# Kernel tuning notes

Measured on AMD Instinct MI355X. Metric: run time of the kernel, lower is better.

## Reference

```python
"""Hybrid decoder trunk: DEPTH layers, each with a macaron pair of half-step SwiGLU FFNs around one parallel-branch token-mixing sub-layer.

The token-mixing sub-layer runs four causal mixers side by side on the same normalised input:
  A: forgetting attention (FoX), 4 heads.
  B: short gated convolution (LFM2 style, width 3).
  C: Conformer convolution module (GLU, depthwise width 31, LayerNorm, swish).
  D: sliding-window GQA, window 128, with attention sinks and a T5 relative bias.
All four take their inputs from one combined input projection. Each branch is projected to D_MODEL, gated per channel by a sigmoid, summed, and passed through one output projection.
Every sub-layer uses sandwich RMSNorm. A per-layer input embedding is added after the second FFN.

Inputs:
  x: (BATCH, SEQ, D_MODEL)
  p: (DEPTH, BATCH, SEQ, 256)
Output: (BATCH, SEQ, D_MODEL)
"""
import math
import jax, jax.numpy as jnp
from jax import lax

D_MODEL = 1024
BATCH = 32
SEQ = 2048
DEPTH = 4

HEAD_DIM = 64
A_HEADS = 4
A_WIDTH = A_HEADS * HEAD_DIM
B_WIDTH = 256
SHORT_CONV = 3
C_WIDTH = 256
CONF_CONV = 31
D_Q_HEADS = 8
D_KV_HEADS = 2
D_GROUP = D_Q_HEADS // D_KV_HEADS
D_WIDTH = D_Q_HEADS * HEAD_DIM
D_KV_WIDTH = D_KV_HEADS * HEAD_DIM
WINDOW = 128
Q_BLOCK = 128
N_BRANCH = 4
REL_BUCKETS = 32
REL_MAX_DIST = 128
PLE_DIM = 256
D_FF = 2816
EPS = 1e-6
NEG_INF = -1e30

A_QKV_END = 3 * A_WIDTH
A_F_END = A_QKV_END + A_HEADS
B_END = A_F_END + 3 * B_WIDTH
C_END = B_END + 2 * C_WIDTH
D_END = C_END + D_WIDTH + 2 * D_KV_WIDTH
N_IN = D_END + N_BRANCH * D_MODEL


def rms_norm(x, g):
    xf = x.astype(jnp.float32)
    y = xf * lax.rsqrt(jnp.mean(xf * xf, axis=-1, keepdims=True) + EPS)
    return (y * g.astype(jnp.float32)).astype(x.dtype)


def layer_norm(x, g, b):
    xf = x.astype(jnp.float32)
    mu = jnp.mean(xf, axis=-1, keepdims=True)
    xc = xf - mu
    y = xc * lax.rsqrt(jnp.mean(xc * xc, axis=-1, keepdims=True) + EPS)
    return (y * g.astype(jnp.float32) + b.astype(jnp.float32)).astype(x.dtype)


def swiglu_ffn(x, w_gu, w_down):
    gate, up = jnp.split(x @ w_gu, 2, axis=-1)
    return (jax.nn.silu(gate) * up) @ w_down


def causal_depthwise_conv(x, w):
    K, C = w.shape
    return lax.conv_general_dilated(
        x, w[:, None, :].astype(x.dtype), window_strides=(1,), padding=[(K - 1, 0)],
        dimension_numbers=('NWC', 'WIO', 'NWC'), feature_group_count=C)


def t5_causal_bucket(dist):
    max_exact = REL_BUCKETS // 2
    large = max_exact + (jnp.log(jnp.maximum(dist, 1).astype(jnp.float32) / max_exact)
                         / math.log(REL_MAX_DIST / max_exact)
                         * (REL_BUCKETS - max_exact)).astype(jnp.int32)
    large = jnp.minimum(large, REL_BUCKETS - 1)
    return jnp.where(dist < max_exact, dist, large)


def forgetting_attention(q, k, v, log_f):
    S, d = q.shape[1], q.shape[3]
    c = jnp.transpose(jnp.cumsum(log_f, axis=1), (0, 2, 1))
    scale = d ** -0.5
    outs = []
    for blk in range(S // Q_BLOCK):
        q0 = blk * Q_BLOCK
        end = q0 + Q_BLOCK
        s = jnp.einsum('bqhd,bkhd->bhqk', q[:, q0:end], k[:, :end]).astype(jnp.float32) * scale
        decay = c[:, :, q0:end, None] - c[:, :, None, :end]
        causal = (q0 + jnp.arange(Q_BLOCK))[:, None] >= jnp.arange(end)[None, :]
        s = jnp.where(causal, s + decay, NEG_INF)
        pr = jax.nn.softmax(s, axis=-1).astype(v.dtype)
        outs.append(jnp.einsum('bhqk,bkhd->bqhd', pr, v[:, :end]))
    return jnp.concatenate(outs, axis=1)


def sliding_window_attention(q, k, v, sinks, band_bias):
    Bn, S, _, d = q.shape
    nb = S // Q_BLOCK
    qb = q.reshape(Bn, nb, Q_BLOCK, D_KV_HEADS, D_GROUP, d)

    def band(t):
        tb = t.reshape(Bn, nb, Q_BLOCK, D_KV_HEADS, d)
        prev = jnp.concatenate([jnp.zeros_like(tb[:, :1]), tb[:, :-1]], axis=1)
        return jnp.concatenate([prev, tb], axis=2)

    kb, vb = band(k), band(v)
    s = jnp.einsum('bnqkgd,bnskd->bnkgqs', qb, kb).astype(jnp.float32) * d ** -0.5
    s = s + band_bias.reshape(D_KV_HEADS, D_GROUP, Q_BLOCK, 2 * Q_BLOCK)
    kj = jnp.arange(2 * Q_BLOCK)[None, :]
    dist = jnp.arange(Q_BLOCK)[:, None] + Q_BLOCK - kj
    in_window = (dist >= 0) & (dist < WINDOW)
    key_pos = jnp.arange(nb)[:, None] * Q_BLOCK - Q_BLOCK + kj
    valid = in_window[None] & (key_pos >= 0)[:, None, :]
    s = jnp.where(valid[None, :, None, None], s, NEG_INF)
    sink = sinks.astype(jnp.float32).reshape(1, 1, D_KV_HEADS, D_GROUP, 1, 1)
    m = jnp.maximum(jnp.max(s, axis=-1, keepdims=True), sink)
    e = jnp.exp(s - m)
    pr = (e / (jnp.sum(e, axis=-1, keepdims=True) + jnp.exp(sink - m))).astype(v.dtype)
    out = jnp.einsum('bnkgqs,bnskd->bnqkgd', pr, vb)
    return out.reshape(Bn, S, D_Q_HEADS * d)


def setup_inputs(seed: int = 0) -> dict:
    key = jax.random.key(seed)
    ks = iter(jax.random.split(key, 48))

    def nrm(shape, scale):
        return scale * jax.random.normal(next(ks), shape, jnp.float32)

    def gain(shape):
        return 1.0 + nrm(shape, 0.05)

    D, F = D_MODEL, D_FF
    return {
        'x': nrm((BATCH, SEQ, D), 1.0),
        'p': nrm((DEPTH, BATCH, SEQ, PLE_DIM), 1.0),
        'ffn1_norm_pre': gain((DEPTH, D)),
        'ffn1_w_gu': nrm((DEPTH, D, 2 * F), D ** -0.5),
        'ffn1_w_down': nrm((DEPTH, F, D), F ** -0.5),
        'ffn1_norm_post': gain((DEPTH, D)),
        'mix_norm_pre': gain((DEPTH, D)),
        'w_in': nrm((DEPTH, D, N_IN), D ** -0.5),
        'b_forget': 3.0 + nrm((DEPTH, A_HEADS), 1.0),
        'b_gate': nrm((DEPTH, N_BRANCH * D), 0.1),
        'conv_short': nrm((DEPTH, SHORT_CONV, B_WIDTH), SHORT_CONV ** -0.5),
        'conv_dw': nrm((DEPTH, CONF_CONV, C_WIDTH), CONF_CONV ** -0.5),
        'conv_dw_bias': nrm((DEPTH, C_WIDTH), 0.02),
        'conv_ln_gain': gain((DEPTH, C_WIDTH)),
        'conv_ln_bias': nrm((DEPTH, C_WIDTH), 0.02),
        'attn_sinks': nrm((DEPTH, D_Q_HEADS), 0.5),
        'rel_bias': nrm((REL_BUCKETS, D_Q_HEADS), 0.5),
        'w_br_a': nrm((DEPTH, A_WIDTH, D), A_WIDTH ** -0.5),
        'w_br_b': nrm((DEPTH, B_WIDTH, D), B_WIDTH ** -0.5),
        'w_br_c': nrm((DEPTH, C_WIDTH, D), C_WIDTH ** -0.5),
        'w_br_d': nrm((DEPTH, D_WIDTH, D), D_WIDTH ** -0.5),
        'w_o': nrm((DEPTH, D, D), D ** -0.5),
        'mix_norm_post': gain((DEPTH, D)),
        'ffn2_norm_pre': gain((DEPTH, D)),
        'ffn2_w_gu': nrm((DEPTH, D, 2 * F), D ** -0.5),
        'ffn2_w_down': nrm((DEPTH, F, D), F ** -0.5),
        'ffn2_norm_post': gain((DEPTH, D)),
        'ple_norm_gate': gain((DEPTH, D)),
        'w_ple_gate': nrm((DEPTH, D, D), D ** -0.5),
        'w_ple': nrm((DEPTH, PLE_DIM, D), PLE_DIM ** -0.5),
        'ple_norm_post': gain((DEPTH, D)),
    }


def reference(x, p, ffn1_norm_pre, ffn1_w_gu, ffn1_w_down, ffn1_norm_post,
              mix_norm_pre, w_in, b_forget, b_gate, conv_short, conv_dw, conv_dw_bias,
              conv_ln_gain, conv_ln_bias, attn_sinks, rel_bias,
              w_br_a, w_br_b, w_br_c, w_br_d, w_o, mix_norm_post,
              ffn2_norm_pre, ffn2_w_gu, ffn2_w_down, ffn2_norm_post,
              ple_norm_gate, w_ple_gate, w_ple, ple_norm_post):
    Bn, S, _ = x.shape
    band_dist = jnp.maximum(jnp.arange(Q_BLOCK)[:, None] + Q_BLOCK - jnp.arange(2 * Q_BLOCK)[None, :], 0)
    band_bias = jnp.transpose(rel_bias[t5_causal_bucket(band_dist)], (2, 0, 1)).astype(jnp.float32)

    h = x
    for i in range(DEPTH):
        f1 = swiglu_ffn(rms_norm(h, ffn1_norm_pre[i]), ffn1_w_gu[i], ffn1_w_down[i])
        h = h + 0.5 * rms_norm(f1, ffn1_norm_post[i])

        u = rms_norm(h, mix_norm_pre[i])
        proj = u @ w_in[i]
        a_qkv = proj[..., :A_QKV_END]
        a_f = proj[..., A_QKV_END:A_F_END]
        b_in = proj[..., A_F_END:B_END]
        c_in = proj[..., B_END:C_END]
        d_qkv = proj[..., C_END:D_END]
        gates = proj[..., D_END:]

        qa, ka, va = [t.reshape(Bn, S, A_HEADS, HEAD_DIM) for t in jnp.split(a_qkv, 3, axis=-1)]
        log_f = jax.nn.log_sigmoid(a_f.astype(jnp.float32) + b_forget[i].astype(jnp.float32))
        ya = forgetting_attention(qa, ka, va, log_f).reshape(Bn, S, A_WIDTH)

        bg, cg, xb = jnp.split(b_in, 3, axis=-1)
        yb = bg * causal_depthwise_conv(cg * xb, conv_short[i])

        glu = c_in[..., :C_WIDTH] * jax.nn.sigmoid(c_in[..., C_WIDTH:])
        yc = causal_depthwise_conv(glu, conv_dw[i]) + conv_dw_bias[i]
        yc = jax.nn.silu(layer_norm(yc, conv_ln_gain[i], conv_ln_bias[i]))

        qd = d_qkv[..., :D_WIDTH].reshape(Bn, S, D_Q_HEADS, HEAD_DIM)
        kd = d_qkv[..., D_WIDTH:D_WIDTH + D_KV_WIDTH].reshape(Bn, S, D_KV_HEADS, HEAD_DIM)
        vd = d_qkv[..., D_WIDTH + D_KV_WIDTH:].reshape(Bn, S, D_KV_HEADS, HEAD_DIM)
        yd = sliding_window_attention(qd, kd, vd, attn_sinks[i], band_bias)

        g = jax.nn.sigmoid(gates + b_gate[i]).reshape(Bn, S, N_BRANCH, D_MODEL)
        merged = (g[..., 0, :] * (ya @ w_br_a[i]) + g[..., 1, :] * (yb @ w_br_b[i])
                  + g[..., 2, :] * (yc @ w_br_c[i]) + g[..., 3, :] * (yd @ w_br_d[i]))
        h = h + rms_norm(merged @ w_o[i], mix_norm_post[i])

        f2 = swiglu_ffn(rms_norm(h, ffn2_norm_pre[i]), ffn2_w_gu[i], ffn2_w_down[i])
        h = h + 0.5 * rms_norm(f2, ffn2_norm_post[i])

        pg = jax.nn.sigmoid(rms_norm(h, ple_norm_gate[i]) @ w_ple_gate[i])
        h = h + pg * rms_norm(p[i] @ w_ple[i], ple_norm_post[i])
    return h
```

## Files before the change

### kernel.hip

```cpp
#include <hip/hip_runtime.h>
#include <hip/hip_cooperative_groups.h>
#include <cstdio>
#include <cstdint>
#include <cmath>
namespace cg = cooperative_groups;

#ifndef MK_ONE_LAUNCH
#define MK_ONE_LAUNCH 1
#endif
namespace pg8 {
#define PG8_LAS __attribute__((address_space(3)))
typedef unsigned short bf16_t;
typedef short bf16x8 __attribute__((ext_vector_type(8)));
typedef float f32x4 __attribute__((ext_vector_type(4)));
typedef unsigned u32x4 __attribute__((ext_vector_type(4)));
typedef unsigned u32x2 __attribute__((ext_vector_type(2)));
constexpr int BM = 256, BK = 64, HALF = 128, HTB = HALF * BK * 2  , STAGE_BYTES = 8 * HTB, NXCD = 8, WGM = 8;

__host__ __device__ __forceinline__ int lds_byte(int r, int c) { const int st = (r >> 4) * 2 + (c >> 5), rr = r & 15, cc = c & 31, ob = rr * 64 + cc * 2; return st * 1024 + (ob ^ (((ob >> 9) & 1) << 5)); }
__host__ __device__ __forceinline__ void stage_rc(int b, int& R, int& C) { const int st = b / 1024, sb = b % 1024, swz = sb ^ (((sb >> 9) & 1) << 5); R = (st >> 1) * 16 + swz / 64; C = (st & 1) * 32 + (swz % 64) / 2; }
__host__ __device__ __forceinline__ int perm32(int rho) { const int n = rho >> 4, i = rho & 15; return 8 * (i >> 2) + 4 * n + (i & 3); }

struct Unit { int pm, pn; };
struct Gemm { const bf16_t* A; const bf16_t* Bt; int M, N, K; };
// ... 381 lines not shown
        if (r < I_BR) { transpose_matrix_item(brc, 256, DM, DM, 0, (bf16_t*)(ws + W_BR), YW, 512, scr, r, lane); continue; } r -= I_BR;
        if (r < I_BRD) { transpose_matrix_item(brd, 512, DM, DM, 0, (bf16_t*)(ws + W_BR), YW, 768, scr, r, lane); continue; } r -= I_BRD;
        if (r < I_SQ) { transpose_matrix_item(wo, DM, DM, DM, 0, (bf16_t*)(ws + W_O), DM, 0, scr, r, lane); continue; } r -= I_SQ;
        if (r < I_SQ) { transpose_matrix_item(wpg, DM, DM, DM, 0, (bf16_t*)(ws + W_PG), DM, 0, scr, r, lane); continue; } r -= I_SQ;
        transpose_matrix_item(wple, PLE, DM, DM, 0, (bf16_t*)(ws + W_PLE), PLE, 0, scr, r, lane);
    }
    float* af = (float*)(ws + W_AF);
    if (part != 1) for (int i = gw * 64 + lane; i < DM * 4; i += NGW * 64) af[i] = win[(size_t)(i >> 2) * NIN + 768 + (i & 3)];
}

__device__ __forceinline__ float log_sigmoid_f(float x) { return fminf(x, 0.f) - log1pf(expf(-fabsf(x))); }
typedef _Float16 h16x2 __attribute__((ext_vector_type(2)));
__device__ __forceinline__ unsigned pkh(float a, float b) { h16x2 v; v.x = (_Float16)a; v.y = (_Float16)b; return __builtin_bit_cast(unsigned, v); }
__device__ __forceinline__ float hlo(unsigned w) { return (float)__builtin_bit_cast(h16x2, w).x; }
__device__ __forceinline__ float hhi(unsigned w) { return (float)__builtin_bit_cast(h16x2, w).y; }
struct RowArgs { const float* hin32; const unsigned short* hin16; float* hout32; unsigned short* hout16; const bf16_t* F; const bf16_t* F2; const float* gpost; float scale; const float* gnext; bf16_t* U; const float* AF; const float* bforget; float* LOGF; const float* p; bf16_t* Pbf; };
struct RowRaw { f32x4 v32[2][2]; u32x4 v16[2]; u32x4 f[2]; u32x4 e[2]; f32x4 p; };
__device__ __forceinline__ void row_load(const RowArgs& R, int m, int lane, RowRaw& q) {
    const size_t off = (size_t)m * DM + 8 * lane;
    if (R.hin32) {
#pragma unroll
        for (int j = 0; j < 2; ++j) { q.v32[j][0] = __builtin_nontemporal_load((const f32x4*)(R.hin32 + off + 512 * j)); q.v32[j][1] = __builtin_nontemporal_load((const f32x4*)(R.hin32 + off + 512 * j + 4)); }
    } else {
#pragma unroll
        for (int j = 0; j < 2; ++j) q.v16[j] = __builtin_nontemporal_load((const u32x4*)(R.hin16 + off + 512 * j));
    }
    if (R.F) {
#pragma unroll
        for (int j = 0; j < 2; ++j) q.f[j] = __builtin_nontemporal_load((const u32x4*)(R.F + off + 512 * j));
    }
    if (R.F2) {
#pragma unroll
        for (int j = 0; j < 2; ++j) q.e[j] = __builtin_nontemporal_load((const u32x4*)(R.F2 + off + 512 * j));
    }
    if (R.p) q.p = __builtin_nontemporal_load((const f32x4*)(R.p + (size_t)m * PLE + 4 * lane));
}
#define UNPK_BF(dst, SRC_) do { const u32x4 t_ = (SRC_); dst[0] = bflo(t_.x); dst[1] = bfhi(t_.x); dst[2] = bflo(t_.y); dst[3] = bfhi(t_.y); dst[4] = bflo(t_.z); dst[5] = bfhi(t_.z); dst[6] = bflo(t_.w); dst[7] = bfhi(t_.w); } while (0)
__device__ __forceinline__ void row_process(const RowArgs& R, int m, int lane, const RowRaw& q, const float (&gp)[2][8], const float (&gn)[2][8], const f32x4 bf) {
    const size_t off = (size_t)m * DM + 8 * lane;
    float v[2][8];
    if (R.hin32) {
#pragma unroll
        for (int j = 0; j < 2; ++j)
#pragma unroll
            for (int e = 0; e < 4; ++e) { v[j][e] = q.v32[j][0][e]; v[j][4 + e] = q.v32[j][1][e]; }
    } else {
#pragma unroll
        for (int j = 0; j < 2; ++j) { const u32x4 w = q.v16[j]; v[j][0] = hlo(w.x); v[j][1] = hhi(w.x); v[j][2] = hlo(w.y); v[j][3] = hhi(w.y); v[j][4] = hlo(w.z); v[j][5] = hhi(w.z); v[j][6] = hlo(w.w); v[j][7] = hhi(w.w); }
    }
    if (R.F) {
        float f[2][8];
#pragma unroll
        for (int j = 0; j < 2; ++j) UNPK_BF(f[j], q.f[j]);
        if (R.F2) {
            float e[2][8]; float ss = 0.f;
#pragma unroll
            for (int j = 0; j < 2; ++j) { UNPK_BF(e[j], q.e[j]);
#pragma unroll
                for (int c = 0; c < 8; ++c) ss += e[j][c] * e[j][c]; }
            const float r = 1.0f / sqrtf(wave_sum(ss) * (1.0f / DM) + EPS);
#pragma unroll
            for (int j = 0; j < 2; ++j)
#pragma unroll
                for (int c = 0; c < 8; ++c) v[j][c] += (1.0f / (1.0f + expf(-f[j][c]))) * (e[j][c] * r * gp[j][c]);
        } else {
            float ss = 0.f;
#pragma unroll
            for (int j = 0; j < 2; ++j)
#pragma unroll
                for (int c = 0; c < 8; ++c) ss += f[j][c] * f[j][c];
            const float r = 1.0f / sqrtf(wave_sum(ss) * (1.0f / DM) + EPS);
#pragma unroll
            for (int j = 0; j < 2; ++j)
#pragma unroll
                for (int c = 0; c < 8; ++c) v[j][c] += R.scale * ((f[j][c] * r) * gp[j][c]);
        }
        if (R.hout32) {
#pragma unroll
            for (int j = 0; j < 2; ++j) { __builtin_nontemporal_store((f32x4){v[j][0], v[j][1], v[j][2], v[j][3]}, (f32x4*)(R.hout32 + off + 512 * j)); __builtin_nontemporal_store((f32x4){v[j][4], v[j][5], v[j][6], v[j][7]}, (f32x4*)(R.hout32 + off + 512 * j + 4)); }
        } else {
#pragma unroll
            for (int j = 0; j < 2; ++j) {
                u32x4 w; w.x = pkh(v[j][0], v[j][1]); w.y = pkh(v[j][2], v[j][3]); w.z = pkh(v[j][4], v[j][5]); w.w = pkh(v[j][6], v[j][7]);
                __builtin_nontemporal_store(w, (u32x4*)(R.hout16 + off + 512 * j));
                v[j][0] = hlo(w.x); v[j][1] = hhi(w.x); v[j][2] = hlo(w.y); v[j][3] = hhi(w.y); v[j][4] = hlo(w.z); v[j][5] = hhi(w.z); v[j][6] = hlo(w.w); v[j][7] = hhi(w.w);
            }
        }
    }
    if (R.gnext) {
        float ss = 0.f;
#pragma unroll
        for (int j = 0; j < 2; ++j)
#pragma unroll
            for (int c = 0; c < 8; ++c) ss += v[j][c] * v[j][c];
        const float r2 = 1.0f / sqrtf(wave_sum(ss) * (1.0f / DM) + EPS);
        float un[2][8];
#pragma unroll
        for (int j = 0; j < 2; ++j) {
#pragma unroll
            for (int c = 0; c < 8; ++c) un[j][c] = (v[j][c] * r2) * gn[j][c];
            u32x4 w; w.x = pk2(un[j][0], un[j][1]); w.y = pk2(un[j][2], un[j][3]); w.z = pk2(un[j][4], un[j][5]); w.w = pk2(un[j][6], un[j][7]);
            *(u32x4*)(R.U + off + 512 * j) = w;
        }
        if (R.AF) {
            f32x4 acc = {0.f, 0.f, 0.f, 0.f};
#pragma unroll
            for (int j = 0; j < 2; ++j)
#pragma unroll
                for (int c = 0; c < 8; ++c) acc = acc + un[j][c] * *(const f32x4*)(R.AF + (size_t)(8 * lane + 512 * j + c) * 4);
            acc[0] = wave_sum(acc[0]); acc[1] = wave_sum(acc[1]); acc[2] = wave_sum(acc[2]); acc[3] = wave_sum(acc[3]);
            if (lane == 0) { f32x4 o; o[0] = log_sigmoid_f(acc[0] + bf[0]); o[1] = log_sigmoid_f(acc[1] + bf[1]); o[2] = log_sigmoid_f(acc[2] + bf[2]); o[3] = log_sigmoid_f(acc[3] + bf[3]); *(f32x4*)(R.LOGF + (size_t)m * 4) = o; }
        }
    }
    if (R.p) { u32x2 w; w.x = pk2(q.p[0], q.p[1]); w.y = pk2(q.p[2], q.p[3]); *(u32x2*)(R.Pbf + (size_t)m * PLE + 4 * lane) = w; }
}
__device__ __forceinline__ void row_pass(const RowArgs& R, int gw, int NGW, int lane) {
    float gp[2][8], gn[2][8];
#pragma unroll
    for (int j = 0; j < 2; ++j)
#pragma unroll
        for (int h = 0; h < 2; ++h) {
            const f32x4 a = R.gpost ? *(const f32x4*)(R.gpost + 8 * lane + 512 * j + 4 * h) : (f32x4){0.f, 0.f, 0.f, 0.f};
            const f32x4 b = R.gnext ? *(const f32x4*)(R.gnext + 8 * lane + 512 * j + 4 * h) : (f32x4){0.f, 0.f, 0.f, 0.f};
#pragma unroll
            for (int e = 0; e < 4; ++e) { gp[j][4 * h + e] = a[e]; gn[j][4 * h + e] = b[e]; }
        }
    const f32x4 bf = R.AF ? *(const f32x4*)R.bforget : (f32x4){0.f, 0.f, 0.f, 0.f};
    RowRaw qa, qb;
    if (gw < M) row_load(R, gw, lane, qa);
    for (int m = gw; m < M; m += 2 * NGW) {
        const int m1 = m + NGW, m2 = m + 2 * NGW;
        if (m1 < M) row_load(R, m1, lane, qb);
        row_process(R, m, lane, qa, gp, gn, bf);
        if (m2 < M) row_load(R, m2, lane, qa);
        if (m1 < M) row_process(R, m1, lane, qb, gp, gn, bf);
    }
}
__device__ __forceinline__ void cumsum_seq(const float* LOGF, float* CUM, int seq, int lane) {
    const int b = seq >> 2, h = seq & 3; const size_t base = ((size_t)b * SEQ + 32 * lane) * 4 + h;
    float s = 0.f;
#pragma unroll 8
    for (int i = 0; i < 32; ++i) s += LOGF[base + 4 * i];
    float incl = s;
#pragma unroll
    for (int o = 1; o < 64; o <<= 1) { const float n = __shfl_up(incl, o); if (lane >= o) incl += n; }
    float run = incl - s;
#pragma unroll 8
    for (int i = 0; i < 32; ++i) { run += LOGF[base + 4 * i]; CUM[base + 4 * i] = run * LOG2E; }
}

__device__ __forceinline__ int crow(int r, int hi) { return (r & 3) + 8 * (r >> 2) + 4 * hi; }
__device__ __forceinline__ int kvperm(int kv) { return (kv & 0x33) | (((kv >> 2) & 1) << 3) | (((kv >> 3) & 1) << 2); }
constexpr int KROW = 144;
template <int TYPE>
__device__ __forceinline__ void attn_tile(f32x16 (&o)[2], float& m, float& l, const bf16x8 (&qr)[4], const LAS unsigned char* Kt, const LAS unsigned char* VTt, int vt_stride,
                                          int kv0, int qpos, float cq, const LAS float* ckv, const LAS float* biasT, bool domask, int r32, int hi) {
    f32x16 p0, p1;
#pragma unroll
    for (int r = 0; r < 16; ++r) { p0[r] = 0.f; p1[r] = 0.f; }
    const LAS unsigned char* kp = Kt + r32 * KROW + 16 * hi;
#pragma unroll
    for (int d0 = 0; d0 < 4; ++d0) {
        const bf16x8 a0 = *(const LAS bf16x8*)(kp + 32 * d0), a1 = *(const LAS bf16x8*)(kp + 32 * KROW + 32 * d0);
        p0 = __builtin_amdgcn_mfma_f32_32x32x16_bf16(a0, qr[d0], p0, 0, 0, 0);
        p1 = __builtin_amdgcn_mfma_f32_32x32x16_bf16(a1, qr[d0], p1, 0, 0, 0);
    }
    if (TYPE == 0) {
#pragma unroll
        for (int g = 0; g < 4; ++g) {
            const f32x4 c0 = *(const LAS f32x4*)(ckv + 8 * g + 4 * hi), c1 = *(const LAS f32x4*)(ckv + 32 + 8 * g + 4 * hi);
#pragma unroll
            for (int e = 0; e < 4; ++e) { p0[4 * g + e] += cq - c0[e]; p1[4 * g + e] += cq - c1[e]; }
        }
        if (domask) {
#pragma unroll
            for (int r = 0; r < 16; ++r) { const int kv = kv0 + crow(r, hi); if (kv > qpos) p0[r] = NEGBIG; if (kv + 32 > qpos) p1[r] = NEGBIG; }
        }
    } else {
#pragma unroll
        for (int r = 0; r < 16; ++r) {
            const int d0 = qpos - (kv0 + crow(r, hi)), d1 = d0 - 32;
            const float b0 = biasT[d0 & 127], b1 = biasT[d1 & 127];
            p0[r] = ((unsigned)d0 < 128u) ? p0[r] + b0 : NEGBIG; p1[r] = ((unsigned)d1 < 128u) ? p1[r] + b1 : NEGBIG;
        }
    }
    float mx = fmaxf(p0[0], p1[0]);
#pragma unroll
    for (int r = 1; r < 16; ++r) mx = fmaxf(mx, fmaxf(p0[r], p1[r]));
    mx = fmaxf(mx, __shfl_xor(mx, 32));
    const float m_old = m, mn = fmaxf(m, mx), alpha = __builtin_amdgcn_exp2f(m - mn); m = mn;
    float s = 0.f;
#pragma unroll
    for (int r = 0; r < 16; ++r) { p0[r] = __builtin_amdgcn_exp2f(p0[r] - mn); p1[r] = __builtin_amdgcn_exp2f(p1[r] - mn); s += p0[r] + p1[r]; }
    l = l * alpha + s;
    if (__any(mn > m_old)) {
#pragma unroll
        for (int r = 0; r < 16; ++r) { o[0][r] *= alpha; o[1][r] *= alpha; }
    }
    bf16x8 pf[4];
    { u32x4 w;
      w.x = cvt_pk_bf16(p0[0], p0[1]); w.y = cvt_pk_bf16(p0[2], p0[3]); w.z = cvt_pk_bf16(p0[4], p0[5]); w.w = cvt_pk_bf16(p0[6], p0[7]); pf[0] = __builtin_bit_cast(bf16x8, w);
      w.x = cvt_pk_bf16(p0[8], p0[9]); w.y = cvt_pk_bf16(p0[10], p0[11]); w.z = cvt_pk_bf16(p0[12], p0[13]); w.w = cvt_pk_bf16(p0[14], p0[15]); pf[1] = __builtin_bit_cast(bf16x8, w);
      w.x = cvt_pk_bf16(p1[0], p1[1]); w.y = cvt_pk_bf16(p1[2], p1[3]); w.z = cvt_pk_bf16(p1[4], p1[5]); w.w = cvt_pk_bf16(p1[6], p1[7]); pf[2] = __builtin_bit_cast(bf16x8, w);
      w.x = cvt_pk_bf16(p1[8], p1[9]); w.y = cvt_pk_bf16(p1[10], p1[11]); w.z = cvt_pk_bf16(p1[12], p1[13]); w.w = cvt_pk_bf16(p1[14], p1[15]); pf[3] = __builtin_bit_cast(bf16x8, w); }
#pragma unroll
    for (int db = 0; db < 2; ++db) {
        const LAS unsigned char* vp = VTt + (32 * db + r32) * vt_stride + 16 * hi;
#pragma unroll
        for (int j = 0; j < 4; ++j) { const bf16x8 a = *(const LAS bf16x8*)(vp + 32 * j); o[db] = __builtin_amdgcn_mfma_f32_32x32x16_bf16(a, pf[j], o[db], 0, 0, 0); }
    }
}
__device__ __forceinline__ void attn_store(const f32x16 (&o)[2], float l, bf16_t* dst  , int hi) {
    const float lt = l + __shfl_xor(l, 32), inv = 1.0f / lt;
#pragma unroll
    for (int db = 0; db < 2; ++db)
#pragma unroll
        for (int g = 0; g < 4; ++g) { u32x2 w; w.x = cvt_pk_bf16(o[db][4 * g] * inv, o[db][4 * g + 1] * inv); w.y = cvt_pk_bf16(o[db][4 * g + 2] * inv, o[db][4 * g + 3] * inv);
            *(u32x2*)(dst + 32 * db + 8 * g + 4 * hi) = w; }
}

constexpr int AVS = 272, A_K = 0, A_VT = 128 * KROW, A_C = A_VT + 64 * AVS, ABUF = A_C + 512;
__device__ __forceinline__ void attnA_unit(LAS unsigned char* lds, const bf16_t* PROJ, const float* CUM, bf16_t* YCAT, int bg, int bl, int h, int qb, int tid, int wave, int lane) {
    const int r32 = lane & 31, hi = lane >> 5, NS = 2 * (qb + 1), q0w = 256 * qb + 32 * wave, qpos = q0w + r32;
    const size_t prow = (size_t)bl * SEQ, grow = (size_t)bg * SEQ;
    bf16x8 qr[4];
    { const bf16_t* qp = PROJ + (prow + qpos) * NPROJ + 64 * h + 8 * hi;
#pragma unroll
      for (int d0 = 0; d0 < 4; ++d0) qr[d0] = *(const bf16x8*)(qp + 16 * d0); }
    const float cq = CUM[(grow + qpos) * 4 + h];
    const int lrow = tid >> 3, lch = tid & 7;
    const bf16_t* kg = PROJ + (prow + lrow) * NPROJ + 256 + 64 * h + 8 * lch;
    const bf16_t* vg = PROJ + (prow + 2 * lane) * NPROJ + 512 + 64 * h + 8 * wave;
    const float* cgp = CUM + (grow + (tid & 127)) * 4 + h;
    const int kst = A_K + lrow * KROW + lch * 16;
    const int vpos = 64 * ((2 * lane) >> 6) + kvperm((2 * lane) & 63), vst = A_VT + (8 * wave) * AVS + vpos * 2;
    u32x4 k0, k1, va, vb; float creg = 0.f;
#define A_LOAD(st) do { const size_t ro = (size_t)(st) * 128 * NPROJ; k0 = *(const u32x4*)(kg + ro); k1 = *(const u32x4*)(kg + ro + (size_t)64 * NPROJ); \
        va = *(const u32x4*)(vg + ro); vb = *(const u32x4*)(vg + ro + NPROJ); if (tid < 128) creg = cgp[(size_t)(st) * 128 * 4]; } while (0)
#define A_STORE(buf) do { LAS unsigned char* bb = lds + (buf) * ABUF; *(LAS u32x4*)(bb + kst) = k0; *(LAS u32x4*)(bb + kst + 64 * KROW) = k1; \
        LAS unsigned* vv = (LAS unsigned*)(bb + vst); \
        vv[0 * (AVS / 4)] = (va.x & 0xffffu) | (vb.x << 16); vv[1 * (AVS / 4)] = (va.x >> 16) | (vb.x & 0xffff0000u); \
        vv[2 * (AVS / 4)] = (va.y & 0xffffu) | (vb.y << 16); vv[3 * (AVS / 4)] = (va.y >> 16) | (vb.y & 0xffff0000u); \
        vv[4 * (AVS / 4)] = (va.z & 0xffffu) | (vb.z << 16); vv[5 * (AVS / 4)] = (va.z >> 16) | (vb.z & 0xffff0000u); \
        vv[6 * (AVS / 4)] = (va.w & 0xffffu) | (vb.w << 16); vv[7 * (AVS / 4)] = (va.w >> 16) | (vb.w & 0xffff0000u); \
        if (tid < 128) *(LAS float*)(bb + A_C + 4 * tid) = creg; } while (0)
    f32x16 o[2];
#pragma unroll
    for (int r = 0; r < 16; ++r) { o[0][r] = 0.f; o[1][r] = 0.f; }
    float m = NEGBIG, l = 0.f;
    A_LOAD(0); A_STORE(0); __syncthreads();
    for (int st = 0; st < NS; ++st) {
        if (st + 1 < NS) A_LOAD(st + 1);
        const LAS unsigned char* bb = lds + (st & 1) * ABUF;
#pragma unroll
        for (int sub = 0; sub < 2; ++sub) {
            const int t = 2 * st + sub;
            if (64 * t <= q0w + 31)
                attn_tile<0>(o, m, l, qr, bb + A_K + sub * 64 * KROW, bb + A_VT + sub * 128, AVS, 64 * t, qpos, cq, (const LAS float*)(bb + A_C) + 64 * sub, (const LAS float*)0, 64 * t + 63 > q0w, r32, hi);
        }
        if (st + 1 < NS) A_STORE((st + 1) & 1);
        __syncthreads();
    }
#undef A_LOAD
#undef A_STORE
    attn_store(o, l, YCAT + (grow + qpos) * YW + 64 * h, hi);
}
constexpr int D_K = 0, D_VT = 4 * 64 * KROW, D_VSTRIDE = 528, D_BIAS = D_VT + 64 * D_VSTRIDE, D_END = D_BIAS + 4 * 128 * 4;
__device__ __forceinline__ void attnD_unit(LAS unsigned char* lds, const bf16_t* PROJ, bf16_t* YCAT, const float* relb, const float* sinks, const CAS unsigned char* bucket, int bg, int bl, int kvh, int n, int tid, int wave, int lane) {
    const int r32 = lane & 31, hi = lane >> 5;
    const size_t prow = (size_t)bl * SEQ, grow = (size_t)bg * SEQ;
#pragma unroll
    for (int it = 0; it < 4; ++it) {
        const int idx = tid + 512 * it, i = idx >> 3, ch = idx & 7, pos = 128 * (n - 1) + i;
        if (pos >= 0) *(LAS u32x4*)(lds + D_K + (i >> 6) * (64 * KROW) + (i & 63) * KROW + ch * 16) = *(const u32x4*)(PROJ + (prow + pos) * NPROJ + 2560 + 64 * kvh + 8 * ch);
    }
#pragma unroll
    for (int it = 0; it < 2; ++it) {
        const int i = 2 * (lane + 64 * it), pos = 128 * (n - 1) + i;
        if (pos >= 0) {
            const bf16_t* src = PROJ + (prow + pos) * NPROJ + 2688 + 64 * kvh + 8 * wave;
            const u32x4 va = *(const u32x4*)src, vb = *(const u32x4*)(src + NPROJ);
            LAS unsigned* vv = (LAS unsigned*)(lds + D_VT + (8 * wave) * D_VSTRIDE + ((i >> 6) * 64 + kvperm(i & 63)) * 2);
            vv[0 * (D_VSTRIDE / 4)] = (va.x & 0xffffu) | (vb.x << 16); vv[1 * (D_VSTRIDE / 4)] = (va.x >> 16) | (vb.x & 0xffff0000u);
            vv[2 * (D_VSTRIDE / 4)] = (va.y & 0xffffu) | (vb.y << 16); vv[3 * (D_VSTRIDE / 4)] = (va.y >> 16) | (vb.y & 0xffff0000u);
            vv[4 * (D_VSTRIDE / 4)] = (va.z & 0xffffu) | (vb.z << 16); vv[5 * (D_VSTRIDE / 4)] = (va.z >> 16) | (vb.z & 0xffff0000u);
            vv[6 * (D_VSTRIDE / 4)] = (va.w & 0xffffu) | (vb.w << 16); vv[7 * (D_VSTRIDE / 4)] = (va.w >> 16) | (vb.w & 0xffff0000u);
        }
    }
    { const int g = tid >> 7, dist = tid & 127; ((LAS float*)(lds + D_BIAS))[tid] = relb[(int)bucket[dist] * 8 + 4 * kvh + g] * LOG2E; }
    __syncthreads();
#pragma unroll 1
    for (int k = wave; k < 16; k += 8) {
        const int g = k >> 2, j = k & 3, hq = 4 * kvh + g, qpos = 128 * n + 32 * j + r32;
        bf16x8 qr[4];
        { const bf16_t* qp = PROJ + (prow + qpos) * NPROJ + 2048 + 64 * hq + 8 * hi;
#pragma unroll
          for (int d0 = 0; d0 < 4; ++d0) qr[d0] = *(const bf16x8*)(qp + 16 * d0); }
        f32x16 o[2];
#pragma unroll
        for (int r = 0; r < 16; ++r) { o[0][r] = 0.f; o[1][r] = 0.f; }
        float m = sinks[hq] * LOG2E, l = (hi == 0) ? 1.0f : 0.0f;
        int jlo = (j >= 2) ? 1 : 0; const int jhi = (j >= 2) ? 3 : 2; if (n == 0 && jlo < 2) jlo = 2;
        for (int jt = jlo; jt <= jhi; ++jt)
            attn_tile<1>(o, m, l, qr, lds + D_K + jt * (64 * KROW), lds + D_VT + jt * 128, D_VSTRIDE, 128 * (n - 1) + 64 * jt, qpos, 0.f, (const LAS float*)0, (const LAS float*)(lds + D_BIAS) + 128 * g, true, r32, hi);
        attn_store(o, l, YCAT + (grow + qpos) * YW + 768 + 64 * hq, hi);
    }
    __syncthreads();
}
constexpr int CW_OFF = 94 * 256 * 4;
__device__ __forceinline__ void conv_weights_to_lds(LAS unsigned char* lds, const float* wdw, int tid) {
    LAS float* w = (LAS float*)(lds + CW_OFF);
#pragma unroll
    for (int it = 0; it < 4; ++it) { const int idx = tid + 512 * it; if (idx < 31 * 64) *(LAS f32x4*)(w + 4 * idx) = *(const f32x4*)(wdw + 4 * idx); }
}
__device__ __forceinline__ void conv_unit(LAS unsigned char* lds, const bf16_t* PROJ, bf16_t* YCAT, const float* wshort, const float* dwb, const float* lng, const float* lnb, int bg, int bl, int tb, int tid, int wave, int lane) {
    const size_t prow = (size_t)bl * SEQ, grow = (size_t)bg * SEQ; const int t0 = 64 * tb;
    {
        const int grp = tid & 31;
        f32x4 w0[3], w1[3];
#pragma unroll
        for (int k = 0; k < 3; ++k) { w0[k] = *(const f32x4*)(wshort + k * 256 + 8 * grp); w1[k] = *(const f32x4*)(wshort + k * 256 + 8 * grp + 4); }
#pragma unroll 2
        for (int it = 0; it < 4; ++it) {
            const int tok = (tid >> 5) + 16 * it, t = t0 + tok;
            const bf16_t* src = PROJ + (prow + t) * NPROJ + 768 + 8 * grp;
            u32x4 c[3], x[3];
#pragma unroll
            for (int k = 0; k < 3; ++k) {
                const int tt = t - 2 + k;
                if (tt >= 0) { c[k] = *(const u32x4*)(src + (k - 2) * NPROJ + 256); x[k] = *(const u32x4*)(src + (k - 2) * NPROJ + 512); }
                else { c[k] = (u32x4){0u, 0u, 0u, 0u}; x[k] = (u32x4){0u, 0u, 0u, 0u}; }
            }
            const u32x4 b = *(const u32x4*)src;
            float acc[8];
#pragma unroll
            for (int e = 0; e < 8; ++e) acc[e] = 0.f;
#pragma unroll
            for (int k = 0; k < 3; ++k) {
                acc[0] += w0[k][0] * (bflo(c[k].x) * bflo(x[k].x)); acc[1] += w0[k][1] * (bfhi(c[k].x) * bfhi(x[k].x)); acc[2] += w0[k][2] * (bflo(c[k].y) * bflo(x[k].y)); acc[3] += w0[k][3] * (bfhi(c[k].y) * bfhi(x[k].y));
                acc[4] += w1[k][0] * (bflo(c[k].z) * bflo(x[k].z)); acc[5] += w1[k][1] * (bfhi(c[k].z) * bfhi(x[k].z)); acc[6] += w1[k][2] * (bflo(c[k].w) * bflo(x[k].w)); acc[7] += w1[k][3] * (bfhi(c[k].w) * bfhi(x[k].w));
            }
            u32x4 w; w.x = cvt_pk_bf16(bflo(b.x) * acc[0], bfhi(b.x) * acc[1]); w.y = cvt_pk_bf16(bflo(b.y) * acc[2], bfhi(b.y) * acc[3]); w.z = cvt_pk_bf16(bflo(b.z) * acc[4], bfhi(b.z) * acc[5]); w.w = cvt_pk_bf16(bflo(b.w) * acc[6], bfhi(b.w) * acc[7]);
            *(u32x4*)(YCAT + (grow + t) * YW + 256 + 8 * grp) = w;
        }
    }
    LAS float* glu = (LAS float*)lds;
#pragma unroll 3
    for (int it = 0; it < 6; ++it) {
        const int idx = tid + 512 * it;
        if (idx < 94 * 32) {
            const int r = idx >> 5, grp = idx & 31, tt = t0 - 30 + r;
            f32x4 g0 = {0.f, 0.f, 0.f, 0.f}, g1 = {0.f, 0.f, 0.f, 0.f};
            if (tt >= 0) {
                const bf16_t* src = PROJ + (prow + tt) * NPROJ + 1536 + 8 * grp;
                const u32x4 a = *(const u32x4*)src, s = *(const u32x4*)(src + 256);
                g0[0] = bflo(a.x) * sigmoid_f(bflo(s.x)); g0[1] = bfhi(a.x) * sigmoid_f(bfhi(s.x)); g0[2] = bflo(a.y) * sigmoid_f(bflo(s.y)); g0[3] = bfhi(a.y) * sigmoid_f(bfhi(s.y));
                g1[0] = bflo(a.z) * sigmoid_f(bflo(s.z)); g1[1] = bfhi(a.z) * sigmoid_f(bfhi(s.z)); g1[2] = bflo(a.w) * sigmoid_f(bflo(s.w)); g1[3] = bfhi(a.w) * sigmoid_f(bfhi(s.w));
            }
            *(LAS f32x4*)(glu + r * 256 + 8 * grp) = g0; *(LAS f32x4*)(glu + r * 256 + 8 * grp + 4) = g1;
        }
    }
    __syncthreads();
    {
        f32x4 acc[8];
#pragma unroll
        for (int i = 0; i < 8; ++i) acc[i] = (f32x4){0.f, 0.f, 0.f, 0.f};
        const LAS float* gb = glu + (8 * wave) * 256 + 4 * lane;
        const LAS float* wl = (const LAS float*)(lds + CW_OFF) + 4 * lane;
#pragma unroll 2
        for (int k = 0; k < 31; ++k) {
            const f32x4 wk = *(const LAS f32x4*)(wl + k * 256);
#pragma unroll
            for (int i = 0; i < 8; ++i) acc[i] = acc[i] + wk * *(const LAS f32x4*)(gb + (i + k) * 256);
        }
        const f32x4 bias = *(const f32x4*)(dwb + 4 * lane), gain = *(const f32x4*)(lng + 4 * lane), lb = *(const f32x4*)(lnb + 4 * lane);
#pragma unroll
        for (int i = 0; i < 8; ++i) {
            const f32x4 v = acc[i] + bias;
            const float mean = wave_sum((v[0] + v[1]) + (v[2] + v[3])) * (1.0f / 256.0f);
            const f32x4 d = v - mean;
            const float var = wave_sum((d[0] * d[0] + d[1] * d[1]) + (d[2] * d[2] + d[3] * d[3])) * (1.0f / 256.0f);
            const float rs = 1.0f / sqrtf(var + EPS);
            f32x4 y = (d * rs) * gain + lb;
#pragma unroll
            for (int e = 0; e < 4; ++e) y[e] = y[e] * sigmoid_f(y[e]);
            u32x2 w; w.x = cvt_pk_bf16(y[0], y[1]); w.y = cvt_pk_bf16(y[2], y[3]);
            *(u32x2*)(YCAT + (grow + t0 + 8 * wave + i) * YW + 512 + 4 * lane) = w;
        }
    }
    __syncthreads();
}
__device__ __forceinline__ void mixer_phase(const CAS Args* a, int L, int half, LAS unsigned char* lds, int bid, int tid, int wave, int lane) {
    const bf16_t* PROJ = (const bf16_t*)(a->ws + WS_PROJ); bf16_t* YCAT = (bf16_t*)(a->ws + WS_YCAT); const float* CUM = (const float*)(a->ws + WS_CUM);
    const int G = gridDim.x, B0 = 16 * half;
    for (int u = bid; u < 256; u += G) {
        const int bl = u >> 4, h = (u >> 2) & 3, pr = u & 3;
        attnA_unit(lds, PROJ, CUM, YCAT, B0 + bl, bl, h, 7 - pr, tid, wave, lane);
        attnA_unit(lds, PROJ, CUM, YCAT, B0 + bl, bl, h, pr, tid, wave, lane);
    }
    for (int u = bid; u < 512; u += G) {
        const int bl = u >> 5, kvh = (u >> 4) & 1, n = u & 15;
        attnD_unit(lds, PROJ, YCAT, a->in[16], a->in[15] + L * 8, a->bucket, B0 + bl, bl, kvh, n, tid, wave, lane);
    }
    conv_weights_to_lds(lds, a->in[11] + (size_t)L * 31 * 256, tid);
    for (int u = bid; u < 512; u += G) {
        const int bl = u >> 5, tb = u & 31;
        conv_unit(lds, PROJ, YCAT, a->in[10] + (size_t)L * 3 * 256, a->in[12] + L * 256, a->in[13] + L * 256, a->in[14] + L * 256, B0 + bl, bl, tb, tid, wave, lane);
    }
}

#define XB_TMO      128
#define XB_XCNT(j)  (256  + 64 * (j))
#define XB_XSUB(j)  (1280 + 64 * (j))
#define XB_XGEN(j)  (2304 + 64 * (j))
#define XB_TOP      3328
#define XB_TOPGEN   3392
#define XCD_BAR_WORDS 3456
#define XB_SPIN_CAP (1u << 22)

__device__ __forceinline__ unsigned xb_ld(unsigned* p)              { return __hip_atomic_load(p, __ATOMIC_RELAXED, __HIP_MEMORY_SCOPE_AGENT); }
__device__ __forceinline__ unsigned xb_add(unsigned* p, unsigned v) { return __hip_atomic_fetch_add(p, v, __ATOMIC_RELAXED, __HIP_MEMORY_SCOPE_AGENT); }
__device__ __forceinline__ unsigned xb_xcc_id() { return (unsigned)__builtin_amdgcn_s_getreg((3 << 11) | 20) & 0xFu; }
#define XB_SPIN(cond, bar) do { unsigned _sp = 0; while (cond) { __builtin_amdgcn_s_sleep(1); \
    if ((++_sp & 255u) == 0u) { if (xb_ld(&(bar)[XB_TMO])) break; if (_sp > XB_SPIN_CAP) { atomicAdd(&(bar)[XB_TMO], 1u); break; } } } } while (0)

struct XcdBarrier {
    unsigned* bar; unsigned x;
    volatile LAS unsigned* st;
};

__device__ __forceinline__ XcdBarrier xcd_barrier_post(unsigned* bar, volatile LAS unsigned* st) {
    XcdBarrier b; b.bar = bar; b.x = xb_xcc_id(); b.st = st;
    if (threadIdx.x == 0) (void)xb_add(&bar[XB_XCNT(b.x)], 1u);
    return b;
}
__device__ __forceinline__ void xcd_barrier_complete(unsigned* bar, unsigned x, unsigned& nloc, unsigned& nx) {
    const unsigned G = gridDim.x * gridDim.y * gridDim.z;
    unsigned sum, cnt, mine, sp = 0u;
    for (;;) {
        sum = 0u; cnt = 0u; mine = 0u;
#pragma unroll
        for (unsigned j = 0; j < 16; ++j) { const unsigned c = xb_ld(&bar[XB_XCNT(j)]); sum += c; cnt += (c > 0u) ? 1u : 0u; mine = (j == x) ? c : mine; }
        if (sum == G) break;
        __builtin_amdgcn_s_sleep(1);
        if ((++sp & 255u) == 0u) { if (xb_ld(&bar[XB_TMO])) break; if (sp > XB_SPIN_CAP) { atomicAdd(&bar[XB_TMO], 1u); break; } }
    }
    nloc = mine > 0u ? mine : 1u; nx = cnt > 0u ? cnt : 1u;
}

__device__ __forceinline__ void xcd_barrier(const XcdBarrier& b) {
    asm volatile("s_waitcnt vmcnt(0)" ::: "memory");
    __syncthreads();
    if (threadIdx.x == 0) {
        unsigned* bar = b.bar;
        __builtin_amdgcn_s_waitcnt(0);
        unsigned nloc = b.st[0], nx = b.st[1];
        if (nloc == 0u) { xcd_barrier_complete(bar, b.x, nloc, nx); b.st[0] = nloc; b.st[1] = nx; }
// ... 124 lines not shown
```

Baseline: 17.85 ms.

## Use lazy max rescaling in attention tiles and reverse FoX KV iteration order

The online-softmax tile now folds the forget-gate or relative-bias term and the running max into the MFMA accumulator init. It rescales only when a tile's max exceeds a threshold, using a permlane32 swap in place of a shuffle for the cross-half max. The FoX branch walks KV tiles from the diagonal backward so the first tile fixes a good reference max and later, decayed tiles rarely trigger rescaling. This removes per-tile subtraction, exp and accumulator rescaling work, at the risk of numerical drift when scores grow up to the threshold above the reference.

```diff
diff --git a/kernel.hip b/kernel.hip
--- a/kernel.hip
+++ b/kernel.hip
@@ -557,12 +557,23 @@
 __device__ __forceinline__ int crow(int r, int hi) { return (r & 3) + 8 * (r >> 2) + 4 * hi; }
 __device__ __forceinline__ int kvperm(int kv) { return (kv & 0x33) | (((kv >> 2) & 1) << 3) | (((kv >> 3) & 1) << 2); }
 constexpr int KROW = 144;
+constexpr float ATT_THR = 8.0f;
 template <int TYPE>
 __device__ __forceinline__ void attn_tile(f32x16 (&o)[2], float& m, float& l, const bf16x8 (&qr)[4], const LAS unsigned char* Kt, const LAS unsigned char* VTt, int vt_stride,
-                                          int kv0, int qpos, float cq, const LAS float* ckv, const LAS float* biasT, bool domask, int r32, int hi) {
+                                          int kv0, int qpos, float cq, const LAS float* ckv, const LAS float* biasT, bool domask, bool first, int r32, int hi) {
     f32x16 p0, p1;
-#pragma unroll
-    for (int r = 0; r < 16; ++r) { p0[r] = 0.f; p1[r] = 0.f; }
+    if (TYPE == 0) {
+        const float cb = cq - m;
+#pragma unroll
+        for (int g = 0; g < 4; ++g) {
+            const f32x4 c0 = *(const LAS f32x4*)(ckv + 8 * g + 4 * hi), c1 = *(const LAS f32x4*)(ckv + 32 + 8 * g + 4 * hi);
+#pragma unroll
+            for (int e = 0; e < 4; ++e) { p0[4 * g + e] = cb - c0[e]; p1[4 * g + e] = cb - c1[e]; }
+        }
+    } else {
+#pragma unroll
+        for (int r = 0; r < 16; ++r) { const int d0 = qpos - (kv0 + crow(r, hi)); p0[r] = biasT[d0 & 127] - m; p1[r] = biasT[(d0 - 32) & 127] - m; }
+    }
     const LAS unsigned char* kp = Kt + r32 * KROW + 16 * hi;
 #pragma unroll
     for (int d0 = 0; d0 < 4; ++d0) {
@@ -571,37 +582,29 @@
         p1 = __builtin_amdgcn_mfma_f32_32x32x16_bf16(a1, qr[d0], p1, 0, 0, 0);
     }
     if (TYPE == 0) {
-#pragma unroll
-        for (int g = 0; g < 4; ++g) {
-            const f32x4 c0 = *(const LAS f32x4*)(ckv + 8 * g + 4 * hi), c1 = *(const LAS f32x4*)(ckv + 32 + 8 * g + 4 * hi);
-#pragma unroll
-            for (int e = 0; e < 4; ++e) { p0[4 * g + e] += cq - c0[e]; p1[4 * g + e] += cq - c1[e]; }
-        }
         if (domask) {
 #pragma unroll
             for (int r = 0; r < 16; ++r) { const int kv = kv0 + crow(r, hi); if (kv > qpos) p0[r] = NEGBIG; if (kv + 32 > qpos) p1[r] = NEGBIG; }
         }
     } else {
 #pragma unroll
-        for (int r = 0; r < 16; ++r) {
-            const int d0 = qpos - (kv0 + crow(r, hi)), d1 = d0 - 32;
-            const float b0 = biasT[d0 & 127], b1 = biasT[d1 & 127];
-            p0[r] = ((unsigned)d0 < 128u) ? p0[r] + b0 : NEGBIG; p1[r] = ((unsigned)d1 < 128u) ? p1[r] + b1 : NEGBIG;
-        }
+        for (int r = 0; r < 16; ++r) { const int d0 = qpos - (kv0 + crow(r, hi)), d1 = d0 - 32; if ((unsigned)d0 >= 128u) p0[r] = NEGBIG; if ((unsigned)d1 >= 128u) p1[r] = NEGBIG; }
     }
     float mx = fmaxf(p0[0], p1[0]);
 #pragma unroll
     for (int r = 1; r < 16; ++r) mx = fmaxf(mx, fmaxf(p0[r], p1[r]));
-    mx = fmaxf(mx, __shfl_xor(mx, 32));
-    const float m_old = m, mn = fmaxf(m, mx), alpha = __builtin_amdgcn_exp2f(m - mn); m = mn;
+    { const auto rr = __builtin_amdgcn_permlane32_swap(__float_as_uint(mx), __float_as_uint(mx), false, false); mx = fmaxf(__uint_as_float(rr[0]), __uint_as_float(rr[1])); }
+    const bool need = first || (mx > ATT_THR);
+    if (__any(need)) {
+        const float dl = need ? mx : 0.f, alpha = __builtin_amdgcn_exp2f(-dl);
+        m += dl; l *= alpha;
+#pragma unroll
+        for (int r = 0; r < 16; ++r) { p0[r] -= dl; p1[r] -= dl; o[0][r] *= alpha; o[1][r] *= alpha; }
+    }
     float s = 0.f;
 #pragma unroll
-    for (int r = 0; r < 16; ++r) { p0[r] = __builtin_amdgcn_exp2f(p0[r] - mn); p1[r] = __builtin_amdgcn_exp2f(p1[r] - mn); s += p0[r] + p1[r]; }
-    l = l * alpha + s;
-    if (__any(mn > m_old)) {
-#pragma unroll
-        for (int r = 0; r < 16; ++r) { o[0][r] *= alpha; o[1][r] *= alpha; }
-    }
+    for (int r = 0; r < 16; ++r) { p0[r] = __builtin_amdgcn_exp2f(p0[r]); p1[r] = __builtin_amdgcn_exp2f(p1[r]); s += p0[r] + p1[r]; }
+    l += s;
     bf16x8 pf[4];
     { u32x4 w;
       w.x = cvt_pk_bf16(p0[0], p0[1]); w.y = cvt_pk_bf16(p0[2], p0[3]); w.z = cvt_pk_bf16(p0[4], p0[5]); w.w = cvt_pk_bf16(p0[6], p0[7]); pf[0] = __builtin_bit_cast(bf16x8, w);
@@ -652,18 +655,20 @@
     f32x16 o[2];
 #pragma unroll
     for (int r = 0; r < 16; ++r) { o[0][r] = 0.f; o[1][r] = 0.f; }
-    float m = NEGBIG, l = 0.f;
-    A_LOAD(0); A_STORE(0); __syncthreads();
-    for (int st = 0; st < NS; ++st) {
-        if (st + 1 < NS) A_LOAD(st + 1);
-        const LAS unsigned char* bb = lds + (st & 1) * ABUF;
-#pragma unroll
-        for (int sub = 0; sub < 2; ++sub) {
+    float m = 0.f, l = 0.f;
+    const int t0w = (q0w + 31) >> 6;
+    A_LOAD(NS - 1); A_STORE(0); __syncthreads();
+    for (int it = 0; it < NS; ++it) {
+        const int st = NS - 1 - it;
+        if (it + 1 < NS) A_LOAD(st - 1);
+        const LAS unsigned char* bb = lds + (it & 1) * ABUF;
+#pragma unroll
+        for (int sub = 1; sub >= 0; --sub) {
             const int t = 2 * st + sub;
-            if (64 * t <= q0w + 31)
-                attn_tile<0>(o, m, l, qr, bb + A_K + sub * 64 * KROW, bb + A_VT + sub * 128, AVS, 64 * t, qpos, cq, (const LAS float*)(bb + A_C) + 64 * sub, (const LAS float*)0, 64 * t + 63 > q0w, r32, hi);
-        }
-        if (st + 1 < NS) A_STORE((st + 1) & 1);
+            if (t <= t0w)
+                attn_tile<0>(o, m, l, qr, bb + A_K + sub * 64 * KROW, bb + A_VT + sub * 128, AVS, 64 * t, qpos, cq, (const LAS float*)(bb + A_C) + 64 * sub, (const LAS float*)0, 64 * t + 63 > q0w, t == t0w, r32, hi);
+        }
+        if (it + 1 < NS) A_STORE((it + 1) & 1);
         __syncthreads();
     }
 #undef A_LOAD
@@ -707,7 +712,7 @@
         float m = sinks[hq] * LOG2E, l = (hi == 0) ? 1.0f : 0.0f;
         int jlo = (j >= 2) ? 1 : 0; const int jhi = (j >= 2) ? 3 : 2; if (n == 0 && jlo < 2) jlo = 2;
         for (int jt = jlo; jt <= jhi; ++jt)
-            attn_tile<1>(o, m, l, qr, lds + D_K + jt * (64 * KROW), lds + D_VT + jt * 128, D_VSTRIDE, 128 * (n - 1) + 64 * jt, qpos, 0.f, (const LAS float*)0, (const LAS float*)(lds + D_BIAS) + 128 * g, true, r32, hi);
+            attn_tile<1>(o, m, l, qr, lds + D_K + jt * (64 * KROW), lds + D_VT + jt * 128, D_VSTRIDE, 128 * (n - 1) + 64 * jt, qpos, 0.f, (const LAS float*)0, (const LAS float*)(lds + D_BIAS) + 128 * g, true, false, r32, hi);
         attn_store(o, l, YCAT + (grow + qpos) * YW + 768 + 64 * hq, hi);
     }
     __syncthreads();
```

Result: no change. 17.79 ms (-0.4%).
